# Performance work log

Measured on AMD Instinct MI355X. Metric: run time of the kernel, lower is better.

Reference implementation:

```python
import jax, jax.numpy as jnp
from jax import lax

D_MODEL = 2048
BATCH = 16
SEQ = 2048
DEPTH = 4
DEC_BATCH = 32
DEC_SEQ = 64
PAST_LEN = 2048

CHUNK = 64
N_A_LAYERS = DEPTH // 2
N_B_LAYERS = DEPTH - N_A_LAYERS
D_RNN = D_MODEL
RG_BLOCKS = 8
RG_BLOCK_W = D_RNN // RG_BLOCKS
CONV_W = 4
RG_C = 8.0
N_HEADS = 16
HEAD_DIM = D_MODEL // N_HEADS
LEFT_CHUNKS = 8
LEFT = LEFT_CHUNKS * CHUNK
BAND = LEFT + CHUNK
REL_CLIP = 128
D_FF = ((8 * D_MODEL // 3 + 255) // 256) * 256
EPS = 1e-6


def _rms_norm(x, g):
    xf = x.astype(jnp.float32)
    y = xf * lax.rsqrt(jnp.mean(xf * xf, axis=-1, keepdims=True) + EPS)
    return (y * g.astype(jnp.float32)).astype(x.dtype)


def _modulate(x, shift, scale):
    return x * (1 + scale[:, None, :]) + shift[:, None, :]


def _causal_conv(x, prev, w, b):
    if prev is None:
        prev = jnp.zeros((x.shape[0], CONV_W - 1, x.shape[2]), x.dtype)
    xp = jnp.concatenate([prev.astype(x.dtype), x], axis=1)
    S = x.shape[1]
    y = b + xp[:, 0:S] * w[0]
    for k in range(1, CONV_W):
        y = y + xp[:, k:k + S] * w[k]
    return y, xp[:, -(CONV_W - 1):]


def _lru_combine(left, right):
    a1, b1 = left
    a2, b2 = right
    return a1 * a2, a2 * b1 + b2


def _rg_lru(x, h0, w_a, b_a, w_i, b_i, lam, pos0):
    B, S, C = x.shape
    xb = x.reshape(B, S, RG_BLOCKS, RG_BLOCK_W)
    r = jax.nn.sigmoid(jnp.einsum('bsni,nij->bsnj', xb, w_a).reshape(B, S, C) + b_a)
    i = jax.nn.sigmoid(jnp.einsum('bsni,nij->bsnj', xb, w_i).reshape(B, S, C) + b_i)
    log_a = -RG_C * r.astype(jnp.float32) * jax.nn.softplus(-lam.astype(jnp.float32))
    a = jnp.exp(log_a)
    mult = jnp.sqrt(-jnp.expm1(2.0 * log_a))
    pos = pos0 + jnp.arange(S)
    mult = jnp.where((pos == 0)[None, :, None], 1.0, mult)
    u = mult * (i * x).astype(jnp.float32)
    a_cum, h = lax.associative_scan(_lru_combine, (a, u), axis=1)
    if h0 is not None:
        h = h + a_cum * h0.astype(jnp.float32)[:, None, :]
    return h.astype(x.dtype), h[:, -1]


def _recurrent_block(xn, conv_prev, h0, p, a, pos0):
    gate = jax.nn.gelu(xn @ p['rg_w_gate'][a])
    xb = xn @ p['rg_w_in'][a]
    xc, conv_new = _causal_conv(xb, conv_prev, p['rg_conv_w'][a], p['rg_conv_b'][a])
    h, h_last = _rg_lru(xc, h0, p['rg_w_a'][a], p['rg_b_a'][a], p['rg_w_i'][a], p['rg_b_i'][a],
                        p['rg_lambda'][a], pos0)
    return (h * gate) @ p['rg_w_out'][a], conv_new, h_last


def _band_attention(q, k_new, v_new, k_past, v_past, rel_table):
    B, S, H, Dh = q.shape
    n_chunks = -(-S // CHUNK)
    s_pad = n_chunks * CHUNK
    if k_past is not None:
        k_past = k_past[:, -LEFT:]
        v_past = v_past[:, -LEFT:]
    n_past = 0 if k_past is None else k_past.shape[1]

    def assemble(new, past):
        parts = [jnp.zeros((B, LEFT - n_past, H, Dh), new.dtype)]
        if past is not None:
            parts.append(past.astype(new.dtype))
        parts += [new, jnp.zeros((B, s_pad - S, H, Dh), new.dtype)]
        return jnp.concatenate(parts, axis=1)

    k_full = assemble(k_new, k_past)
    v_full = assemble(v_new, v_past)
    rows = jnp.arange(LEFT + s_pad)
    valid = (rows >= LEFT - n_past) & (rows < LEFT + S)
    q_blocks = jnp.pad(q, ((0, 0), (0, s_pad - S), (0, 0), (0, 0)))
    q_blocks = q_blocks.reshape(B, n_chunks, CHUNK, H, Dh).transpose(1, 0, 2, 3, 4)
    qi = jnp.arange(CHUNK)[:, None]
    kj = jnp.arange(BAND)[None, :]
    rel_idx = jnp.clip(LEFT + qi - kj, -REL_CLIP, REL_CLIP) + REL_CLIP
    bias = rel_table[rel_idx].astype(jnp.float32).transpose(2, 0, 1)
    scale = HEAD_DIM ** -0.5

    def one_chunk(args):
        qb, c = args
        start = c * CHUNK
        kb = lax.dynamic_slice_in_dim(k_full, start, BAND, axis=1)
        vb = lax.dynamic_slice_in_dim(v_full, start, BAND, axis=1)
        vmask = lax.dynamic_slice_in_dim(valid, start, BAND, axis=0)
        s = jnp.einsum('bqhd,bkhd->bhqk', qb, kb).astype(jnp.float32) * scale + bias
        s = jnp.where(vmask, s, -1e30)
        pr = jax.nn.softmax(s, axis=-1).astype(vb.dtype)
        return jnp.einsum('bhqk,bkhd->bqhd', pr, vb)

    out = lax.map(one_chunk, (q_blocks, jnp.arange(n_chunks)))
    return out.transpose(1, 0, 2, 3, 4).reshape(B, s_pad, H, Dh)[:, :S]


def _trunk(x, c, pos0, conv_state, rnn_state, k_cache, v_cache, p):
    B, S, _ = x.shape
    cs = jax.nn.silu(c)
    conv_out, rnn_out = [], []
    k_new = None
    v_new = None
    for layer in range(DEPTH):
        mod = cs @ p['ada_w'][layer] + p['ada_b'][layer]
        sh1, sc1, g1, sh2, sc2, g2 = jnp.split(mod, 6, axis=-1)
        if layer == N_A_LAYERS:
            kvn = _rms_norm(x, p['g_kv'])
            k_new = (kvn @ p['w_k']).reshape(B, S, N_HEADS, HEAD_DIM)
            v_new = (kvn @ p['w_v']).reshape(B, S, N_HEADS, HEAD_DIM)
        hn = _modulate(_rms_norm(x, p['g_mix'][layer]), sh1, sc1)
        if layer < N_A_LAYERS:
            cp = None if conv_state is None else conv_state[layer]
            h0 = None if rnn_state is None else rnn_state[layer]
            out, cst, hst = _recurrent_block(hn, cp, h0, p, layer, pos0)
            conv_out.append(cst)
            rnn_out.append(hst)
        else:
            bl = layer - N_A_LAYERS
            q = (hn @ p['w_q'][bl]).reshape(B, S, N_HEADS, HEAD_DIM)
            o = _band_attention(q, k_new, v_new, k_cache, v_cache, p['rel_bias'][bl])
            out = o.reshape(B, S, N_HEADS * HEAD_DIM) @ p['w_o'][bl]
        x = x + g1[:, None, :] * out
        hf = _modulate(_rms_norm(x, p['g_ffn'][layer]), sh2, sc2)
        ff = (jax.nn.silu(hf @ p['ffn_w1'][layer]) * (hf @ p['ffn_w3'][layer])) @ p['ffn_w2'][layer]
        x = x + g2[:, None, :] * ff
    y = _rms_norm(x, p['g_final'])
    return y, jnp.stack(conv_out), jnp.stack(rnn_out), k_new, v_new


def setup_inputs(seed: int = 0) -> dict:
    key = jax.random.key(seed)
    ks = iter(jax.random.split(key, 40))
    f32 = jnp.float32

    def nrm(shape, scale):
        return jax.random.normal(next(ks), shape, f32) * scale

    D = D_MODEL
    HHD = N_HEADS * HEAD_DIM
    l_cache = min(LEFT, PAST_LEN)
    u = jax.random.uniform(next(ks), (N_A_LAYERS, D_RNN), f32, 0.9, 0.999)
    a0 = u ** (1.0 / RG_C)
    rg_lambda = jnp.log(a0) - jnp.log1p(-a0)
    return {
        'x_prompt': nrm((BATCH, SEQ, D), 1.0),
        'x_sample': nrm((DEC_BATCH, DEC_SEQ, D), 1.0),
        'c_prompt': nrm((BATCH, D), 1.0),
        'c_sample': nrm((DEC_BATCH, D), 1.0),
        'state_conv': nrm((N_A_LAYERS, DEC_BATCH, CONV_W - 1, D_RNN), 1.0),
        'state_rnn': nrm((N_A_LAYERS, DEC_BATCH, D_RNN), 0.5),
        'cache_k': nrm((DEC_BATCH, l_cache, N_HEADS, HEAD_DIM), 1.0),
        'cache_v': nrm((DEC_BATCH, l_cache, N_HEADS, HEAD_DIM), 1.0),
        'ada_w': nrm((DEPTH, D, 6 * D), D ** -0.5),
        'ada_b': nrm((DEPTH, 6 * D), 0.02),
        'g_mix': 1.0 + nrm((DEPTH, D), 0.02),
        'g_ffn': 1.0 + nrm((DEPTH, D), 0.02),
        'rg_w_in': nrm((N_A_LAYERS, D, D_RNN), D ** -0.5),
        'rg_w_gate': nrm((N_A_LAYERS, D, D_RNN), D ** -0.5),
        'rg_conv_w': nrm((N_A_LAYERS, CONV_W, D_RNN), CONV_W ** -0.5),
        'rg_conv_b': nrm((N_A_LAYERS, D_RNN), 0.02),
        'rg_w_a': nrm((N_A_LAYERS, RG_BLOCKS, RG_BLOCK_W, RG_BLOCK_W), RG_BLOCK_W ** -0.5),
        'rg_b_a': nrm((N_A_LAYERS, D_RNN), 0.02),
        'rg_w_i': nrm((N_A_LAYERS, RG_BLOCKS, RG_BLOCK_W, RG_BLOCK_W), RG_BLOCK_W ** -0.5),
        'rg_b_i': nrm((N_A_LAYERS, D_RNN), 0.02),
        'rg_lambda': rg_lambda,
        'rg_w_out': nrm((N_A_LAYERS, D_RNN, D), D_RNN ** -0.5),
        'g_kv': 1.0 + nrm((D,), 0.02),
        'w_k': nrm((D, HHD), D ** -0.5),
        'w_v': nrm((D, HHD), D ** -0.5),
        'w_q': nrm((N_B_LAYERS, D, HHD), D ** -0.5),
        'w_o': nrm((N_B_LAYERS, HHD, D), HHD ** -0.5),
        'rel_bias': nrm((N_B_LAYERS, 2 * REL_CLIP + 1, N_HEADS), 0.5),
        'ffn_w1': nrm((DEPTH, D, D_FF), D ** -0.5),
        'ffn_w3': nrm((DEPTH, D, D_FF), D ** -0.5),
        'ffn_w2': nrm((DEPTH, D_FF, D), D_FF ** -0.5),
        'g_final': 1.0 + nrm((D,), 0.02),
    }


def reference(x_prompt, x_sample, c_prompt, c_sample, state_conv, state_rnn, cache_k, cache_v,
              ada_w, ada_b, g_mix, g_ffn, rg_w_in, rg_w_gate, rg_conv_w, rg_conv_b, rg_w_a, rg_b_a,
              rg_w_i, rg_b_i, rg_lambda, rg_w_out, g_kv, w_k, w_v, w_q, w_o, rel_bias,
              ffn_w1, ffn_w3, ffn_w2, g_final):
    p = {
        'ada_w': ada_w, 'ada_b': ada_b, 'g_mix': g_mix, 'g_ffn': g_ffn,
        'rg_w_in': rg_w_in, 'rg_w_gate': rg_w_gate, 'rg_conv_w': rg_conv_w, 'rg_conv_b': rg_conv_b,
        'rg_w_a': rg_w_a, 'rg_b_a': rg_b_a, 'rg_w_i': rg_w_i, 'rg_b_i': rg_b_i,
        'rg_lambda': rg_lambda, 'rg_w_out': rg_w_out, 'g_kv': g_kv, 'w_k': w_k, 'w_v': w_v,
        'w_q': w_q, 'w_o': w_o, 'rel_bias': rel_bias,
        'ffn_w1': ffn_w1, 'ffn_w3': ffn_w3, 'ffn_w2': ffn_w2, 'g_final': g_final,
    }
    y_prompt, conv_prompt, rnn_prompt, k_p, v_p = _trunk(x_prompt, c_prompt, 0, None, None, None, None, p)
    keep = min(LEFT, x_prompt.shape[1])
    k_prompt = k_p[:, -keep:]
    v_prompt = v_p[:, -keep:]
    y_sample, conv_sample, rnn_sample, k_sample, v_sample = _trunk(
        x_sample, c_sample, PAST_LEN, state_conv, state_rnn, cache_k, cache_v, p)
    return (y_prompt, y_sample, conv_prompt, rnn_prompt, k_prompt, v_prompt,
            conv_sample, rnn_sample, k_sample, v_sample)
```

## Files before the change

kernel.hip:

```cpp
#include <hip/hip_runtime.h>
#include <cstdio>
#include <cstdint>

typedef unsigned short bf16_t;
typedef short bf16x8 __attribute__((ext_vector_type(8)));
typedef float f32x4 __attribute__((ext_vector_type(4)));
typedef float f32x2 __attribute__((ext_vector_type(2)));
typedef unsigned u32x2 __attribute__((ext_vector_type(2)));
typedef unsigned u32x4 __attribute__((ext_vector_type(4)));
#define LAS __attribute__((address_space(3)))

constexpr int D = 2048, DFF = 5632, NH = 16, HD = 128;
constexpr int PB = 16, PS = 2048, SB = 32, SS = 64;
constexpr int TP = PB * PS;
constexpr int TS = SB * SS;
constexpr int T = TP + TS;
constexpr int NBB = PB + SB;
constexpr int MODW = 6 * D;
constexpr int LEFT = 512, BAND = 576, RELC = 128;
constexpr float EPS = 1e-6f;

constexpr size_t O_Y = 0;
constexpr int XPITCH = 2 * 2048;
constexpr size_t O_CONVP = (size_t)T * D;
// ... 1 lines not shown
constexpr size_t O_KP = O_RNNP + 2 * PB * D;
constexpr size_t O_VP = O_KP + (size_t)PB * LEFT * D;
constexpr size_t O_CONVS = O_VP + (size_t)PB * LEFT * D;
constexpr size_t O_RNNS = O_CONVS + 2 * SB * 3 * D;
constexpr size_t O_KS = O_RNNS + 2 * SB * D;
constexpr size_t O_VS = O_KS + (size_t)SB * SS * D;
constexpr size_t O_END = O_VS + (size_t)SB * SS * D;
static_assert(O_END == 114032640, "output size");

constexpr size_t MiB = 1u << 20;
constexpr size_t WS_CTL = 0, CTL_ZERO_BYTES = 1 * MiB;
constexpr size_t WS_MOD = 1 * MiB;
constexpr size_t WS_WGI = 10 * MiB;
constexpr size_t WS_WRGO = 42 * MiB;
constexpr size_t WS_WAI = 58 * MiB;
constexpr size_t WS_WKV = 62 * MiB;
constexpr size_t WS_WQ = 78 * MiB;
constexpr size_t WS_WO = 94 * MiB;
constexpr size_t WS_W13 = 110 * MiB;
constexpr size_t WS_W2 = 286 * MiB;
constexpr size_t WS_HN = 374 * MiB;
constexpr size_t WS_BA = 510 * MiB;
constexpr size_t WS_BB = 646 * MiB;
constexpr size_t WS_BC = 782 * MiB;
constexpr size_t WS_HID = 918 * MiB;
constexpr size_t WS_KS = 1292 * MiB;
constexpr size_t WS_VS = 1364 * MiB;
constexpr size_t WS_SSQ = 1454 * MiB;
constexpr size_t SSQ_BYTES = 9 * (size_t)34816 * 8;
constexpr size_t WS_GM = 1438 * MiB;
constexpr size_t WS_SHW = 1442 * MiB;
constexpr size_t SHW_GI = 0, SHW_Q = 2 * 48 * 4096, SHW_13 = SHW_Q + 2 * 48 * 2048;
constexpr size_t WS_END = 1458 * MiB;
constexpr int CW_BAR = 4096;

__device__ __forceinline__ float bf2f(bf16_t b) { return __uint_as_float(((unsigned)b) << 16); }
__device__ __forceinline__ unsigned f2bf(float f) { unsigned u = __float_as_uint(f); return (u + 0x7fffu + ((u >> 16) & 1u)) >> 16; }
__device__ __forceinline__ unsigned pk2(float lo, float hi) { return f2bf(lo) | (f2bf(hi) << 16); }
__device__ __forceinline__ int row_bb(int m) { return m < TP ? (m >> 11) : PB + ((m - TP) >> 6); }
__device__ __forceinline__ float fast_sigmoid(float x) { return __builtin_amdgcn_rcpf(1.0f + __expf(-x)); }
__device__ __forceinline__ f32x4 sigmoid4(const f32x4& x) { const f32x4 t = x * (-1.4426950408889634f); f32x4 e; e[0] = __builtin_amdgcn_exp2f(t[0]); e[1] = __builtin_amdgcn_exp2f(t[1]); e[2] = __builtin_amdgcn_exp2f(t[2]); e[3] = __builtin_amdgcn_exp2f(t[3]);
    const f32x4 d = e + 1.0f; f32x4 s; s[0] = __builtin_amdgcn_rcpf(d[0]); s[1] = __builtin_amdgcn_rcpf(d[1]); s[2] = __builtin_amdgcn_rcpf(d[2]); s[3] = __builtin_amdgcn_rcpf(d[3]); return s; }
__device__ __forceinline__ f32x4 gelu_tanh4(const f32x4& x) { const f32x4 u = (x * x * 0.044715f + 1.0f) * x * 1.5957691216057308f; return x * sigmoid4(u); }
__device__ __forceinline__ float gelu_tanh_fast(float x) { const float u = 1.5957691216057308f * (x + 0.044715f * x * x * x); return x * __builtin_amdgcn_rcpf(1.0f + __expf(-u)); }
#define LDS_WAIT() asm volatile("s_waitcnt lgkmcnt(0)" ::: "memory")
#define VM_WAIT() asm volatile("s_waitcnt vmcnt(0)" ::: "memory")

namespace pg8 {
#define PG8_LAS __attribute__((address_space(3)))
typedef unsigned short bf16_t;
typedef short bf16x8 __attribute__((ext_vector_type(8)));
typedef float f32x4 __attribute__((ext_vector_type(4)));
typedef unsigned u32x4 __attribute__((ext_vector_type(4)));
constexpr int BM = 256, BK = 64, HALF = 128, HTB = HALF * BK * 2  , STAGE_BYTES = 8 * HTB, NXCD = 8, WGM = 8;

__host__ __device__ __forceinline__ int lds_byte(int r, int c) { const int st = (r >> 4) * 2 + (c >> 5), rr = r & 15, cc = c & 31, ob = rr * 64 + cc * 2; return st * 1024 + (ob ^ (((ob >> 9) & 1) << 5)); }
__host__ __device__ __forceinline__ void stage_rc(int b, int& R, int& C) { const int st = b / 1024, sb = b % 1024, swz = sb ^ (((sb >> 9) & 1) << 5); R = (st >> 1) * 16 + swz / 64; C = (st & 1) * 32 + (swz % 64) / 2; }
__host__ __device__ __forceinline__ int perm32(int rho) { const int n = rho >> 4, i = rho & 15; return 8 * (i >> 2) + 4 * n + (i & 3); }

struct Unit { int pm, pn; };
struct Gemm { const bf16_t* A; const bf16_t* Bt; int M, N, K; };

template <int WG  > struct StaticOrderT {
    int nM, nN, nwg, G, c;
    __host__ __device__ void init(int M, int N, int G_, int c_) { nM = M / BM; nN = N / BM; nwg = nM * nN; G = G_; c = c_; }
    __host__ __device__ bool next(int i, Unit& u) const {
        const long L = (long)i * G + c; if (L >= nwg) return false;
        int wgid = (int)L; { const int q = nwg / NXCD, r = nwg % NXCD, xcd = wgid % NXCD, off = wgid / NXCD; wgid = (xcd < r ? xcd * (q + 1) : r * (q + 1) + (xcd - r) * q) + off; }
        const int nig = WG * nN, gid = wgid / nig, fm = gid * WG, gsz = (nM - fm) < WG ? (nM - fm) : WG;
        u.pm = fm + ((wgid % nig) % gsz); u.pn = (wgid % nig) / gsz; return true;
    }
    __device__ __forceinline__ void a_ready(const Unit&) const {}
    __device__ __forceinline__ void done(const Unit&) const {}
};
typedef StaticOrderT<WGM> StaticOrder;
#ifndef WG_GI
#define WG_GI 4
#endif
#ifndef WG_KV
#define WG_KV 4
#endif
#ifndef WG_Q
#define WG_Q 4
#endif
#ifndef WG_F13
#define WG_F13 4
#endif
#ifndef WG_R
#define WG_R 4
#endif
#ifndef WG_F2
#define WG_F2 4
#endif
typedef StaticOrderT<WG_GI> ORD_GI; typedef StaticOrderT<WG_KV> ORD_KV; typedef StaticOrderT<WG_Q> ORD_Q; typedef StaticOrderT<WG_F13> ORD_F13; typedef StaticOrderT<WG_R> ORD_R; typedef StaticOrderT<WG_F2> ORD_F2;
__device__ __forceinline__ unsigned cvt_pk_bf16(float lo, float hi) { unsigned r; asm volatile("v_cvt_pk_bf16_f32 %0, %1, %2" : "=v"(r) : "v"(lo), "v"(hi)); return r; }
typedef unsigned long long ssq_t;
constexpr float SSQ_SCALE = 65536.0f;
__device__ __forceinline__ ssq_t ssq_fix(float s) { return (ssq_t)(s * SSQ_SCALE + 0.5f); }
__device__ __forceinline__ float rstd_of(ssq_t ssq) { return __builtin_amdgcn_rsqf((float)ssq * (1.0f / (SSQ_SCALE * D)) + EPS); }
__device__ __forceinline__ u32x4 pack8(const f32x4& v0, const f32x4& v1) { u32x4 w; w.x = cvt_pk_bf16(v0[0], v0[1]); w.y = cvt_pk_bf16(v0[2], v0[3]); w.z = cvt_pk_bf16(v1[0], v1[1]); w.w = cvt_pk_bf16(v1[2], v1[3]); return w; }
__device__ __forceinline__ float sq4(const f32x4& o) { return (o[0] * o[0] + o[1] * o[1]) + (o[2] * o[2] + o[3] * o[3]); }

__device__ __forceinline__ void unpack8(const u32x4& w, f32x4& lo, f32x4& hi) {
    lo[0] = __uint_as_float(w.x << 16); lo[1] = __uint_as_float(w.x & 0xffff0000u); lo[2] = __uint_as_float(w.y << 16); lo[3] = __uint_as_float(w.y & 0xffff0000u);
    hi[0] = __uint_as_float(w.z << 16); hi[1] = __uint_as_float(w.z & 0xffff0000u); hi[2] = __uint_as_float(w.w << 16); hi[3] = __uint_as_float(w.w & 0xffff0000u); }
__device__ __forceinline__ void resid_body(const f32x4 (&acc)[2][2][4][2], int row0  , int col0  , int fq,
                                           bf16_t* __restrict__ x, const float* __restrict__ gvec, bf16_t* __restrict__ xg, const float* __restrict__ gm, bf16_t* __restrict__ xkv, const float* __restrict__ gkv, ssq_t* __restrict__ ssq) {
#pragma unroll
    for (int ai = 0; ai < 2; ++ai) { const int bb = row_bb(row0 + ai * HALF);
        f32x4 g[2][2], q[2][2]; u32x4 xw[4][2];
#pragma unroll
        for (int bj = 0; bj < 2; ++bj)
#pragma unroll
            for (int n = 0; n < 2; ++n) { g[bj][n] = *(const f32x4*)(gvec + (size_t)bb * MODW + col0 + bj * HALF + 4 * n); q[bj][n] = xg ? *(const f32x4*)(gm + (size_t)bb * D + col0 + bj * HALF + 4 * n) : (f32x4){0.f, 0.f, 0.f, 0.f}; }
#pragma unroll
        for (int m = 0; m < 4; ++m)
#pragma unroll
            for (int bj = 0; bj < 2; ++bj) xw[m][bj] = *(const u32x4*)(x + (size_t)(row0 + ai * HALF + m * 16) * XPITCH + col0 + bj * HALF);
        asm volatile("s_waitcnt vmcnt(0)" ::: "memory");
#pragma unroll
        for (int m = 0; m < 4; ++m) { const int row = row0 + ai * HALF + m * 16; float s = 0.f;
#pragma unroll
            for (int bj = 0; bj < 2; ++bj) { f32x4 o0, o1; unpack8(xw[m][bj], o0, o1); o0 = o0 + g[bj][0] * acc[ai][bj][m][0]; o1 = o1 + g[bj][1] * acc[ai][bj][m][1];
                const u32x4 pw = pack8(o0, o1); *(u32x4*)(x + (size_t)row * XPITCH + col0 + bj * HALF) = pw;
                unpack8(pw, o0, o1);
                s += sq4(o0) + sq4(o1);
                if (xg) *(u32x4*)(xg + (size_t)row * D + col0 + bj * HALF) = pack8(o0 * q[bj][0], o1 * q[bj][1]);
                if (xkv) *(u32x4*)(xkv + (size_t)row * D + col0 + bj * HALF) = pack8(o0 * *(const f32x4*)(gkv + col0 + bj * HALF), o1 * *(const f32x4*)(gkv + col0 + bj * HALF + 4)); }
            s += __int_as_float(__builtin_amdgcn_ds_swizzle(__float_as_int(s), 0x401f));
            { auto r2 = __builtin_amdgcn_permlane32_swap(__float_as_uint(s), __float_as_uint(s), false, false); s = __uint_as_float(r2[0]) + __uint_as_float(r2[1]); }
            if (fq == 0) __hip_atomic_fetch_add(ssq + row, ssq_fix(s), __ATOMIC_RELAXED, __HIP_MEMORY_SCOPE_AGENT); }
    }
}
struct EpiResidP {
    static constexpr bool PERM = true, AFTER_DRAIN = false;
    bf16_t* x; const float* gvec;
    bf16_t* xg; const float* gm;
    bf16_t* xkv; const float* gkv;
    ssq_t* ssq;
    __device__ __forceinline__ void operator()(const f32x4 (&acc)[2][2][4][2], const Unit& u, int wr, int wc, int fr, int fq) const {
        resid_body(acc, u.pm * BM + wr * 64 + fr, u.pn * BM + wc * 32 + 8 * fq, fq, x, gvec, xg, gm, xkv, gkv, ssq);
    }
};
__device__ __forceinline__ void gatein_body(const f32x4 (&acc)[2][2][4][2], int row0, int n0  , bool isx, bf16_t* __restrict__ gate, bf16_t* __restrict__ xb, float* __restrict__ convp, float* __restrict__ convs,
                                            const ssq_t* __restrict__ ssq, const float* __restrict__ shw) {
    const int col0 = n0 - (isx ? D : 0);
    ssq_t rs[2][4]; f32x4 sh[2][2][2];
#pragma unroll
    for (int ai = 0; ai < 2; ++ai) { const int bb = row_bb(row0 + ai * HALF);
#pragma unroll
        for (int m = 0; m < 4; ++m) rs[ai][m] = ssq[row0 + ai * HALF + m * 16];
#pragma unroll
        for (int bj = 0; bj < 2; ++bj)
#pragma unroll
            for (int n = 0; n < 2; ++n) sh[ai][bj][n] = *(const f32x4*)(shw + (size_t)bb * (2 * D) + n0 + bj * HALF + 4 * n); }
#pragma unroll
    for (int ai = 0; ai < 2; ++ai)
#pragma unroll
        for (int m = 0; m < 4; ++m) { const int row = row0 + ai * HALF + m * 16; const float r = rstd_of(rs[ai][m]);
            float* cdst = nullptr;
            if (isx) { if (row < TP) { const int b = row >> 11, t = row & (PS - 1); if (t >= PS - 3) cdst = convp + ((size_t)b * 3 + (t - (PS - 3))) * D; }
                       else { const int mm = row - TP, b = mm >> 6, t = mm & (SS - 1); if (t >= SS - 3) cdst = convs + ((size_t)b * 3 + (t - (SS - 3))) * D; } }
#pragma unroll
            for (int bj = 0; bj < 2; ++bj) { f32x4 v0 = acc[ai][bj][m][0] * r + sh[ai][bj][0], v1 = acc[ai][bj][m][1] * r + sh[ai][bj][1]; const int c = col0 + bj * HALF;
                if (!isx) {
                    v0 = gelu_tanh4(v0); v1 = gelu_tanh4(v1);
                    *(u32x4*)(gate + (size_t)row * D + c) = pack8(v0, v1);
                } else {
                    *(u32x4*)(xb + (size_t)row * D + c) = pack8(v0, v1);
                    if (cdst) { *(f32x4*)(cdst + c) = v0; *(f32x4*)(cdst + c + 4) = v1; }
                } } }
}
struct EpiGateInP {
    static constexpr bool PERM = true, AFTER_DRAIN = false;
    bf16_t* gate; bf16_t* xb; float* convp; float* convs; const ssq_t* ssq; const float* shw;
    __device__ __forceinline__ void operator()(const f32x4 (&acc)[2][2][4][2], const Unit& u, int wr, int wc, int fr, int fq) const {
        gatein_body(acc, u.pm * BM + wr * 64 + fr, u.pn * BM + wc * 32 + 8 * fq, u.pn >= 8, gate, xb, convp, convs, ssq, shw);
    }
};
__device__ __forceinline__ void ffn13_body(const f32x4 (&acc)[2][2][4][2], int row0, int n0, int hcol0, bf16_t* __restrict__ hid, const ssq_t* __restrict__ ssq, const float* __restrict__ shw) {
    ssq_t rs[2][4]; f32x4 sh[2][2][2];
#pragma unroll
    for (int ai = 0; ai < 2; ++ai) { const int bb = row_bb(row0 + ai * HALF);
#pragma unroll
        for (int m = 0; m < 4; ++m) rs[ai][m] = ssq[row0 + ai * HALF + m * 16];
#pragma unroll
        for (int bj = 0; bj < 2; ++bj)
#pragma unroll
            for (int n = 0; n < 2; ++n) sh[ai][bj][n] = *(const f32x4*)(shw + (size_t)bb * (2 * DFF) + n0 + bj * HALF + 4 * n); }
#pragma unroll
    for (int ai = 0; ai < 2; ++ai)
#pragma unroll
        for (int m = 0; m < 4; ++m) { const int row = row0 + ai * HALF + m * 16; const float r = rstd_of(rs[ai][m]);
            const f32x4 a0 = acc[ai][0][m][0] * r + sh[ai][0][0], a1 = acc[ai][0][m][1] * r + sh[ai][0][1], b0 = acc[ai][1][m][0] * r + sh[ai][1][0], b1 = acc[ai][1][m][1] * r + sh[ai][1][1];
            const f32x4 h0 = a0 * sigmoid4(a0) * b0, h1 = a1 * sigmoid4(a1) * b1;
            *(u32x4*)(hid + (size_t)row * DFF + hcol0) = pack8(h0, h1); }
}
struct EpiFfn13P {
    static constexpr bool PERM = true, AFTER_DRAIN = false;
    bf16_t* hid; const ssq_t* ssq; const float* shw;
    __device__ __forceinline__ void operator()(const f32x4 (&acc)[2][2][4][2], const Unit& u, int wr, int wc, int fr, int fq) const {
        ffn13_body(acc, u.pm * BM + wr * 64 + fr, u.pn * BM + wc * 32 + 8 * fq, u.pn * HALF + wc * 32 + 8 * fq, hid, ssq, shw);
    }
};
__device__ __forceinline__ void kv_body(const f32x4 (&acc)[2][2][4][2], int row0, int col0, bool isv, bf16_t* __restrict__ kvp  , bf16_t* __restrict__ kvs  , float* __restrict__ out, const ssq_t* __restrict__ ssq) {
    ssq_t rs[2][4];
#pragma unroll
    for (int ai = 0; ai < 2; ++ai)
#pragma unroll
        for (int m = 0; m < 4; ++m) rs[ai][m] = ssq[row0 + ai * HALF + m * 16];
#pragma unroll
    for (int ai = 0; ai < 2; ++ai)
#pragma unroll
        for (int m = 0; m < 4; ++m) { const int row = row0 + ai * HALF + m * 16; const float r = rstd_of(rs[ai][m]);
            float* fdst = nullptr; bf16_t* dst;
            if (row < TP) { const int b = row >> 11, t = row & (PS - 1); dst = kvp + (size_t)row * D; if (t >= PS - LEFT) fdst = out + (isv ? O_VP : O_KP) + ((size_t)b * LEFT + (t - (PS - LEFT))) * D; }
            else { const int mm = row - TP, b = mm >> 6, t = mm & (SS - 1); dst = kvs + ((size_t)b * BAND + LEFT + t) * D; fdst = out + (isv ? O_VS : O_KS) + (size_t)mm * D; }
#pragma unroll
            for (int bj = 0; bj < 2; ++bj) { const f32x4 v0 = acc[ai][bj][m][0] * r, v1 = acc[ai][bj][m][1] * r; const int c = col0 + bj * HALF;
                *(u32x4*)(dst + c) = pack8(v0, v1);
                if (fdst) { *(f32x4*)(fdst + c) = v0; *(f32x4*)(fdst + c + 4) = v1; } } }
}
struct EpiKVP {
    static constexpr bool PERM = true, AFTER_DRAIN = false;
    bf16_t* kb; bf16_t* vb; bf16_t* ks; bf16_t* vs; float* out; const ssq_t* ssq;
    __device__ __forceinline__ void operator()(const f32x4 (&acc)[2][2][4][2], const Unit& u, int wr, int wc, int fr, int fq) const {
        const bool isv = u.pn >= 8;
        kv_body(acc, u.pm * BM + wr * 64 + fr, (isv ? u.pn - 8 : u.pn) * BM + wc * 32 + 8 * fq, isv, isv ? vb : kb, isv ? vs : ks, out, ssq);
    }
};
__device__ __forceinline__ void q_body(const f32x4 (&acc)[2][2][4][2], int row0, int col0, bf16_t* __restrict__ q, const ssq_t* __restrict__ ssq, const float* __restrict__ shw) {
    ssq_t rs[2][4]; f32x4 sh[2][2][2];
#pragma unroll
    for (int ai = 0; ai < 2; ++ai) { const int bb = row_bb(row0 + ai * HALF);
#pragma unroll
        for (int m = 0; m < 4; ++m) rs[ai][m] = ssq[row0 + ai * HALF + m * 16];
#pragma unroll
        for (int bj = 0; bj < 2; ++bj)
#pragma unroll
            for (int n = 0; n < 2; ++n) sh[ai][bj][n] = *(const f32x4*)(shw + (size_t)bb * D + col0 + bj * HALF + 4 * n); }
#pragma unroll
    for (int ai = 0; ai < 2; ++ai)
#pragma unroll
        for (int m = 0; m < 4; ++m) { const int row = row0 + ai * HALF + m * 16; const float r = rstd_of(rs[ai][m]);
#pragma unroll
            for (int bj = 0; bj < 2; ++bj) *(u32x4*)(q + (size_t)row * D + col0 + bj * HALF) = pack8(acc[ai][bj][m][0] * r + sh[ai][bj][0], acc[ai][bj][m][1] * r + sh[ai][bj][1]); }
}
struct EpiNull {
    static constexpr bool PERM = true, AFTER_DRAIN = false;
    __device__ __forceinline__ void operator()(const f32x4 (&acc)[2][2][4][2], const Unit& u, int wr, int wc, int fr, int fq) const {
#pragma unroll
        for (int ai = 0; ai < 2; ++ai)
#pragma unroll
            for (int bj = 0; bj < 2; ++bj) asm volatile("" :: "v"(acc[ai][bj][0][0]), "v"(acc[ai][bj][0][1]), "v"(acc[ai][bj][1][0]), "v"(acc[ai][bj][1][1]), "v"(acc[ai][bj][2][0]), "v"(acc[ai][bj][2][1]), "v"(acc[ai][bj][3][0]), "v"(acc[ai][bj][3][1])); }
};
struct EpiQP {
    static constexpr bool PERM = true, AFTER_DRAIN = false;
    bf16_t* q; const ssq_t* ssq; const float* shw;
    __device__ __forceinline__ void operator()(const f32x4 (&acc)[2][2][4][2], const Unit& u, int wr, int wc, int fr, int fq) const {
        q_body(acc, u.pm * BM + wr * 64 + fr, u.pn * BM + wc * 32 + 8 * fq, q, ssq, shw);
    }
};

template <class Epi, class Sched, bool ALIGN_EPI = false, bool SP2 = false, int AUXA = 0, int AUXB = 0  >
__device__ __forceinline__ void gemm_phase(PG8_LAS unsigned char* lds, const Gemm g, const Sched& S, const Epi& E, int tid_in) {
    int tid_ = tid_in; asm volatile("" : "+v"(tid_));
    const int tid = tid_, wid = __builtin_amdgcn_readfirstlane(tid >> 6), lane = tid & 63, wr = wid >> 2, wc = wid & 3, fr = lane & 15, fq = lane >> 4;
    const int K = g.K, nt = K / BK;
    unsigned voffA[2], voffB[2];
#pragma unroll
    for (int i = 0; i < 2; ++i) { int R, C; stage_rc(tid * 16 + i * 8192, R, C); const int Rb = Epi::PERM ? ((R & ~31) + perm32(R & 31)) : R;
        voffA[i] = (unsigned)(R * K + C) * 2u; voffB[i] = (unsigned)(Rb * K + C) * 2u; }
    const size_t kstep = (size_t)(BK * 2);
    const size_t hstep = (size_t)HALF * K * 2;
    const size_t tstep = 2 * hstep;
    const unsigned ldsw = (unsigned)wid * 1024u;
    const int aoff = lds_byte(wr * 64 + fr, fq * 8), boff = lds_byte(wc * 32 + fr, fq * 8);
#define PG8_SA(b, h) (((b) * 2 + (h)) * HTB)
#define PG8_SB(b, h) ((4 + (b) * 2 + (h)) * HTB)
    constexpr int AUX_voffA = AUXA, AUX_voffB = AUXB;
#define PG8_STAGE(bufoff, gbase, voff) do { _Pragma("unroll") for (int _i = 0; _i < 2; ++_i) \
        __builtin_amdgcn_global_load_lds((const unsigned*)((const char*)(gbase) + (voff)[_i]), (PG8_LAS unsigned*)(lds + (bufoff) + ldsw + _i * 8192), 16, 0, AUX_##voff); } while (0)
#define PG8_LDA(dst, b, h) do { _Pragma("unroll") for (int m = 0; m < 4; ++m) _Pragma("unroll") for (int k = 0; k < 2; ++k) dst[m][k] = *(const PG8_LAS bf16x8*)(lds + PG8_SA(b, h) + aoff + m * 2048 + k * 1024); } while (0)
#define PG8_LDB(dst, b, h) do { _Pragma("unroll") for (int n = 0; n < 2; ++n) _Pragma("unroll") for (int k = 0; k < 2; ++k) dst[n][k] = *(const PG8_LAS bf16x8*)(lds + PG8_SB(b, h) + boff + n * 2048 + k * 1024); } while (0)
#define PG8_MMA(ai, bj, At, Bt) do { __builtin_amdgcn_s_setprio(1); _Pragma("unroll") for (int m = 0; m < 4; ++m) _Pragma("unroll") for (int n = 0; n < 2; ++n) _Pragma("unroll") for (int k = 0; k < 2; ++k) \
        acc[ai][bj][m][n] = __builtin_amdgcn_mfma_f32_16x16x32_bf16(Bt[n][k], At[m][k], acc[ai][bj][m][n], 0, 0, 0); __builtin_amdgcn_s_setprio(0); } while (0)
#define PG8_WAIT_V(n) asm volatile("s_waitcnt vmcnt(" #n ")" ::: "memory")
#define PG8_WAIT_L(n) asm volatile("s_waitcnt lgkmcnt(" #n ")" ::: "memory")
#define PG8_BAR __builtin_amdgcn_s_barrier()
#define PG8_SCHED __builtin_amdgcn_sched_barrier(0)
    Unit cur, nxt; int ui = 0;
    if (!S.next(0, cur)) return;
    f32x4 acc[2][2][4][2];
#pragma unroll
    for (int a = 0; a < 2; ++a)
#pragma unroll
        for (int b = 0; b < 2; ++b)
#pragma unroll
            for (int m = 0; m < 4; ++m)
#pragma unroll
                for (int n = 0; n < 2; ++n) acc[a][b][m][n] = (f32x4){0.f, 0.f, 0.f, 0.f};
    bf16x8 At[4][2], B0[2][2], B1[2][2];
    const char* cA = (const char*)g.A + (size_t)cur.pm * tstep; const char* cB = (const char*)g.Bt + (size_t)cur.pn * tstep;
    S.a_ready(cur);
    if constexpr (SP2) {
        PG8_STAGE(PG8_SB(0, 0), cB, voffB); PG8_STAGE(PG8_SB(0, 1), cB + hstep, voffB); PG8_STAGE(PG8_SA(0, 0), cA, voffA); PG8_STAGE(PG8_SA(0, 1), cA + hstep, voffA);
        if (wr == 1) PG8_BAR;
        PG8_WAIT_V(2); PG8_BAR;
        PG8_STAGE(PG8_SB(1, 0), cB + kstep, voffB); PG8_STAGE(PG8_SA(1, 0), cA + kstep, voffA); PG8_STAGE(PG8_SB(1, 1), cB + hstep + kstep, voffB);
        PG8_WAIT_V(6); PG8_BAR;
    } else {
        PG8_STAGE(PG8_SB(0, 0), cB, voffB); PG8_STAGE(PG8_SA(0, 0), cA, voffA); PG8_STAGE(PG8_SB(0, 1), cB + hstep, voffB); PG8_STAGE(PG8_SA(0, 1), cA + hstep, voffA);
        if (wr == 1) PG8_BAR;
        PG8_WAIT_V(4); PG8_BAR;
        PG8_STAGE(PG8_SB(1, 0), cB + kstep, voffB); PG8_STAGE(PG8_SA(1, 0), cA + kstep, voffA); PG8_STAGE(PG8_SB(1, 1), cB + hstep + kstep, voffB);
        PG8_WAIT_V(6); PG8_BAR;
    }
    for (;;) {
        const bool has_next = S.next(ui + 1, nxt);
        const char* nA = has_next ? (const char*)g.A + (size_t)nxt.pm * tstep : cA; const char* nB = has_next ? (const char*)g.Bt + (size_t)nxt.pn * tstep : cB;
        for (int t = 0; t < nt; t += 2) {
            const bool last = (t == nt - 2);
            const char* a1 = cA + (size_t)(t + 1) * kstep;
            const char* a2 = last ? nA : cA + (size_t)(t + 2) * kstep; const char* b2 = last ? nB : cB + (size_t)(t + 2) * kstep;
            const char* a3 = a2 + kstep; const char* b3 = b2 + kstep;
            if (last && has_next) S.a_ready(nxt);
            if constexpr (SP2) {
            PG8_LDB(B0, 0, 0); PG8_LDB(B1, 0, 1); PG8_SCHED; PG8_LDA(At, 0, 0); PG8_STAGE(PG8_SA(1, 1), a1 + hstep, voffA);
            PG8_WAIT_V(8); PG8_WAIT_L(0); PG8_BAR; PG8_MMA(0, 0, At, B0); PG8_MMA(0, 1, At, B1); PG8_BAR; PG8_SCHED;
            PG8_LDA(At, 0, 1); PG8_STAGE(PG8_SB(0, 0), b2, voffB); PG8_STAGE(PG8_SB(0, 1), b2 + hstep, voffB); PG8_STAGE(PG8_SA(0, 0), a2, voffA);
            PG8_WAIT_V(8); PG8_WAIT_L(0); PG8_BAR; PG8_MMA(1, 0, At, B0); PG8_MMA(1, 1, At, B1); PG8_BAR; PG8_SCHED;
            PG8_LDB(B0, 1, 0); PG8_LDB(B1, 1, 1); PG8_SCHED; PG8_LDA(At, 1, 0); PG8_STAGE(PG8_SA(0, 1), a2 + hstep, voffA);
            PG8_WAIT_V(8); PG8_WAIT_L(0); PG8_BAR; PG8_MMA(0, 0, At, B0); PG8_MMA(0, 1, At, B1); PG8_BAR; PG8_SCHED;
            PG8_LDA(At, 1, 1); PG8_STAGE(PG8_SB(1, 0), b3, voffB); PG8_STAGE(PG8_SB(1, 1), b3 + hstep, voffB); PG8_STAGE(PG8_SA(1, 0), a3, voffA);
            PG8_WAIT_V(8); PG8_WAIT_L(0); PG8_BAR; PG8_MMA(1, 0, At, B0); PG8_MMA(1, 1, At, B1); PG8_BAR; PG8_SCHED;
            } else {
            PG8_LDB(B0, 0, 0); PG8_SCHED; PG8_LDA(At, 0, 0); PG8_STAGE(PG8_SA(1, 1), a1 + hstep, voffA);
            PG8_WAIT_L(8); PG8_BAR; PG8_WAIT_L(0); PG8_MMA(0, 0, At, B0); PG8_BAR; PG8_SCHED;
            PG8_LDB(B1, 0, 1); PG8_STAGE(PG8_SB(0, 0), b2, voffB);
            PG8_BAR; PG8_WAIT_L(0); PG8_MMA(0, 1, At, B1); PG8_BAR;
            PG8_LDA(At, 0, 1); PG8_STAGE(PG8_SA(0, 0), a2, voffA);
            PG8_BAR; PG8_WAIT_L(0); PG8_MMA(1, 0, At, B0); PG8_BAR; PG8_SCHED;
            PG8_STAGE(PG8_SB(0, 1), b2 + hstep, voffB);
            PG8_WAIT_V(6); PG8_BAR; PG8_MMA(1, 1, At, B1); PG8_BAR;
            PG8_LDB(B0, 1, 0); PG8_SCHED; PG8_LDA(At, 1, 0); PG8_STAGE(PG8_SA(0, 1), a2 + hstep, voffA);
            PG8_WAIT_L(8); PG8_BAR; PG8_WAIT_L(0); PG8_MMA(0, 0, At, B0); PG8_BAR; PG8_SCHED;
            PG8_LDB(B1, 1, 1); PG8_STAGE(PG8_SB(1, 0), b3, voffB);
            PG8_BAR; PG8_WAIT_L(0); PG8_MMA(0, 1, At, B1); PG8_BAR;
            PG8_LDA(At, 1, 1); PG8_STAGE(PG8_SA(1, 0), a3, voffA);
            PG8_BAR; PG8_WAIT_L(0); PG8_MMA(1, 0, At, B0); PG8_BAR; PG8_SCHED;
            PG8_STAGE(PG8_SB(1, 1), b3 + hstep, voffB);
            PG8_WAIT_V(6); PG8_BAR; PG8_MMA(1, 1, At, B1); PG8_BAR;
            }
        }
        if constexpr (ALIGN_EPI) { if (wr == 0) PG8_BAR; }
        if constexpr (!Epi::AFTER_DRAIN) { E(acc, cur, wr, wc, fr, fq); S.done(cur); }
        if (!has_next) break;
#pragma unroll
        for (int a = 0; a < 2; ++a)
#pragma unroll
            for (int b = 0; b < 2; ++b)
#pragma unroll
                for (int m = 0; m < 4; ++m)
#pragma unroll
                    for (int n = 0; n < 2; ++n) acc[a][b][m][n] = (f32x4){0.f, 0.f, 0.f, 0.f};
        cur = nxt; cA = nA; cB = nB; ++ui;
        if constexpr (ALIGN_EPI) { if (wr == 1) PG8_BAR; }
    }
    PG8_WAIT_V(0);
    if constexpr (!ALIGN_EPI) { if (wr == 0) PG8_BAR; }
    PG8_BAR;
    if constexpr (Epi::AFTER_DRAIN) { E.fused(acc, cur, wr, wc, fr, fq, lds, wid, lane); S.done(cur); }
#undef PG8_SA
#undef PG8_SB
#undef PG8_STAGE
#undef PG8_LDA
#undef PG8_LDB
#undef PG8_MMA
#undef PG8_WAIT_V
#undef PG8_WAIT_L
#undef PG8_BAR
#undef PG8_SCHED
}
}
#undef LAS
#define LAS __attribute__((address_space(3)))
#define XB_TMO      128
#define XB_XCNT(j)  (256  + 64 * (j))
#define XB_XSUB(j)  (1280 + 64 * (j))
// ... 283 lines not shown
            float h = Ae * H + Be; H = At * H + Bt;
#pragma unroll
            for (int rgi = 0; rgi < 4; ++rgi) { h = acc[m][0][rgi] * h + acc[m][1][rgi]; acc[m][1][rgi] = h; } }
#pragma unroll
        for (int m = 0; m < 4; ++m)
#pragma unroll
            for (int rgi = 0; rgi < 4; ++rgi) { bf16_t* gp = GT + (16 * m + 4 * fq + rgi) * GP + 16 * wid + fr; *gp = (bf16_t)f2bf(acc[m][1][rgi] * bf2f(*gp)); }
        if (!more && fq == 0) rnn_out[ch] = H;
        __syncthreads();
#pragma unroll
        for (int i = 0; i < 2; ++i) { const int p = tid + 512 * i, row = p >> 4, pc = p & 15; *(u32x4*)(hgo + (mc + row) * D + gcol + 8 * pc) = *(const u32x4*)(GT + row * GP + 8 * pc); }
        __syncthreads();
        if (more) {
#pragma unroll
            for (int i = 0; i < 5; ++i) { const int p = t2 + 512 * i; if (p < 67 * 32) *reinterpret_cast<bf16x8*>(XB + (p >> 5) * XP + 8 * (p & 31)) = px[i]; }
#pragma unroll
            for (int i = 0; i < 2; ++i) { const int p = t2 + 512 * i; *reinterpret_cast<bf16x8*>(GT + (p >> 4) * GP + 8 * (p & 15)) = pg[i]; }
            __syncthreads(); }
    }
    __syncthreads();
}

__device__ __forceinline__ void rglru_phase(char* lds, const bf16_t* xb, const bf16_t* gin, bf16_t* hgo, const bf16_t* wai, const float* cw, const float* cb, const float* b_a, const float* b_i, const float* lam,
                                            const float* sconv, const float* srnn, float* rnnp, float* rnns, int vcu, int G, int tid) {
    for (int uu = vcu; uu < (PB + SB) * 16; uu += G) { const bool samp = uu >= PB * 16; const int u = samp ? uu - PB * 16 : uu; const int b = u >> 4, n = (u >> 1) & 7, hf = u & 1;
        rg_unit(lds, xb, gin, hgo, wai + (size_t)n * 512 * 256, cw, cb, b_a, b_i, lam, samp ? sconv + (size_t)b * 3 * D : nullptr, samp ? srnn + (size_t)b * D : nullptr, (samp ? rnns : rnnp) + (size_t)b * D,
                samp ? (size_t)TP + (size_t)b * SS : (size_t)b * PS, samp ? 1 : PS / 64, n * 256, hf, !samp, tid); }
}
}

constexpr int NWAVES = 8;
constexpr int RING_BYTES = 139264;
constexpr int MISC_OFF = RING_BYTES + 320;
constexpr int LDS_BYTES = 147456;
using pg8::bf16_t;

__device__ __forceinline__ float lane_xor_f(float v, int lane4) { return __int_as_float(__builtin_amdgcn_ds_bpermute(lane4, __float_as_int(v))); }
__device__ __forceinline__ float wave_sum(float v, int lane) {
#pragma unroll
    for (int o = 1; o < 64; o <<= 1) v += lane_xor_f(v, (lane ^ o) << 2);
    return v;
}
__device__ __forceinline__ float wave_max(float v, int lane) {
#pragma unroll
    for (int o = 1; o < 64; o <<= 1) v = fmaxf(v, lane_xor_f(v, (lane ^ o) << 2));
    return v;
}

struct Args { const float* in[32]; float* out; unsigned char* ws; };
typedef const __attribute__((address_space(4))) unsigned char* kaptr_t;
__device__ __forceinline__ kaptr_t ka_fresh() { kaptr_t ka = (kaptr_t)__builtin_amdgcn_kernarg_segment_ptr(); asm volatile("" : "+s"(ka)); return ka; }
__device__ __forceinline__ const float* arg_in(kaptr_t ka, int i) { return *(const float* const __attribute__((address_space(4)))*)(ka + 8 * i); }
__device__ __forceinline__ float* arg_out(kaptr_t ka) { return *(float* const __attribute__((address_space(4)))*)(ka + 8 * 32); }
__device__ __forceinline__ unsigned char* arg_ws(kaptr_t ka) { return *(unsigned char* const __attribute__((address_space(4)))*)(ka + 8 * 33); }
#define GAS __attribute__((address_space(1)))
struct TItem { const GAS float* W; GAS bf16_t* WT; int K, N, mode, off, item; };
__device__ __forceinline__ void t_load(const TItem& t, float (&v)[32], int lane) {
    const int nblk = t.N / 32, kb = t.item / nblk, nb = t.item % nblk; const GAS float* p = t.W + (size_t)(64 * kb + (lane >> 5)) * t.N + 32 * nb + (lane & 31);
#pragma unroll
    for (int i = 0; i < 32; ++i) v[i] = p[(size_t)(2 * i) * t.N];
}
__device__ __forceinline__ void t_finish(const TItem& t, const float (&v)[32], LAS float* scr, int lane) {
    const int nblk = t.N / 32, kb = t.item / nblk, nb = t.item % nblk, k0 = 64 * kb, n0 = 32 * nb;
#pragma unroll
    for (int i = 0; i < 32; ++i) scr[(2 * i + (lane >> 5)) * 33 + (lane & 31)] = v[i];
    LDS_WAIT(); asm volatile("" ::: "memory");
    const int c = lane & 7;
// ... 281 lines not shown
```

Before: 13.24 ms.

## Prefetch GEMM epilogue norm statistics and shift vectors into LDS via async DMA

At the start of each GEMM tile, the per-row sum-of-squares values and the per-sequence adaLN shift vectors the epilogue needs are now issued as global_load_lds DMA into a double-buffered LDS area. The gate-in, FFN13, KV and Q epilogues then read them from LDS instead of global memory. This aims to hide the epilogue's scattered global loads behind the main MMA loop. In exchange the LDS allocation grows, which may reduce occupancy, and it relies on the ordering of the DMA relative to the existing waits and barriers.

```diff
diff --git a/kernel.hip b/kernel.hip
--- a/kernel.hip
+++ b/kernel.hip
@@ -57,6 +57,7 @@
 constexpr size_t WS_SHW = 1442 * MiB;
 constexpr size_t SHW_GI = 0, SHW_Q = 2 * 48 * 4096, SHW_13 = SHW_Q + 2 * 48 * 2048;
 constexpr size_t WS_END = 1458 * MiB;
+constexpr int EPI_LDS_OFF = 139264 + 2048, EPI_LDS_HALF = 6144;
 constexpr int CW_BAR = 4096;
 
 __device__ __forceinline__ float bf2f(bf16_t b) { return __uint_as_float(((unsigned)b) << 16); }
@@ -123,6 +124,13 @@
 constexpr float SSQ_SCALE = 65536.0f;
 __device__ __forceinline__ ssq_t ssq_fix(float s) { return (ssq_t)(s * SSQ_SCALE + 0.5f); }
 __device__ __forceinline__ float rstd_of(ssq_t ssq) { return __builtin_amdgcn_rsqf((float)ssq * (1.0f / (SSQ_SCALE * D)) + EPS); }
+__device__ __forceinline__ void dma1k(const void* gsrc_lane, PG8_LAS unsigned char* dst_wave) { __builtin_amdgcn_global_load_lds((const unsigned*)gsrc_lane, (PG8_LAS unsigned*)dst_wave, 16, 0, 0); }
+__device__ __forceinline__ void prefetch_norm(PG8_LAS unsigned char* area, const ssq_t* ssq, const float* shw, int shw_pitch, int pm, int pn, int wid, int lane) {
+    if (wid < 2) dma1k(ssq + (size_t)pm * BM + wid * 128 + 2 * lane, area + wid * 1024);
+    else if (wid < 6 && shw) { const int k = wid - 2, bb = row_bb(pm * BM + (k >> 1) * HALF + (k & 1) * 64); dma1k(shw + (size_t)bb * shw_pitch + pn * BM + 4 * lane, area + 2048 + k * 1024); }
+}
+__device__ __forceinline__ ssq_t lds_ssq(PG8_LAS unsigned char* area, int lrow) { return *(const PG8_LAS ssq_t*)(area + lrow * 8); }
+__device__ __forceinline__ f32x4 lds_shw(PG8_LAS unsigned char* area, int k, int lcol) { return *(const PG8_LAS f32x4*)(area + 2048 + k * 1024 + lcol * 4); }
 __device__ __forceinline__ u32x4 pack8(const f32x4& v0, const f32x4& v1) { u32x4 w; w.x = cvt_pk_bf16(v0[0], v0[1]); w.y = cvt_pk_bf16(v0[2], v0[3]); w.z = cvt_pk_bf16(v1[0], v1[1]); w.w = cvt_pk_bf16(v1[2], v1[3]); return w; }
 __device__ __forceinline__ float sq4(const f32x4& o) { return (o[0] * o[0] + o[1] * o[1]) + (o[2] * o[2] + o[3] * o[3]); }
 
@@ -163,22 +171,23 @@
     bf16_t* xg; const float* gm;
     bf16_t* xkv; const float* gkv;
     ssq_t* ssq;
-    __device__ __forceinline__ void operator()(const f32x4 (&acc)[2][2][4][2], const Unit& u, int wr, int wc, int fr, int fq) const {
+    __device__ __forceinline__ void prefetch(PG8_LAS unsigned char*, const Unit&, int, int) const {}
+    __device__ __forceinline__ void operator()(const f32x4 (&acc)[2][2][4][2], const Unit& u, int wr, int wc, int fr, int fq, PG8_LAS unsigned char*) const {
         resid_body(acc, u.pm * BM + wr * 64 + fr, u.pn * BM + wc * 32 + 8 * fq, fq, x, gvec, xg, gm, xkv, gkv, ssq);
     }
 };
 __device__ __forceinline__ void gatein_body(const f32x4 (&acc)[2][2][4][2], int row0, int n0  , bool isx, bf16_t* __restrict__ gate, bf16_t* __restrict__ xb, float* __restrict__ convp, float* __restrict__ convs,
-                                            const ssq_t* __restrict__ ssq, const float* __restrict__ shw) {
+                                            PG8_LAS unsigned char* area, int lrow0  , int lcol0  , int wr) {
     const int col0 = n0 - (isx ? D : 0);
     ssq_t rs[2][4]; f32x4 sh[2][2][2];
 #pragma unroll
-    for (int ai = 0; ai < 2; ++ai) { const int bb = row_bb(row0 + ai * HALF);
-#pragma unroll
-        for (int m = 0; m < 4; ++m) rs[ai][m] = ssq[row0 + ai * HALF + m * 16];
+    for (int ai = 0; ai < 2; ++ai) {
+#pragma unroll
+        for (int m = 0; m < 4; ++m) rs[ai][m] = lds_ssq(area, lrow0 + ai * HALF + m * 16);
 #pragma unroll
         for (int bj = 0; bj < 2; ++bj)
 #pragma unroll
-            for (int n = 0; n < 2; ++n) sh[ai][bj][n] = *(const f32x4*)(shw + (size_t)bb * (2 * D) + n0 + bj * HALF + 4 * n); }
+            for (int n = 0; n < 2; ++n) sh[ai][bj][n] = lds_shw(area, ai * 2 + wr, lcol0 + bj * HALF + 4 * n); }
 #pragma unroll
     for (int ai = 0; ai < 2; ++ai)
 #pragma unroll
@@ -199,20 +208,21 @@
 struct EpiGateInP {
     static constexpr bool PERM = true, AFTER_DRAIN = false;
     bf16_t* gate; bf16_t* xb; float* convp; float* convs; const ssq_t* ssq; const float* shw;
-    __device__ __forceinline__ void operator()(const f32x4 (&acc)[2][2][4][2], const Unit& u, int wr, int wc, int fr, int fq) const {
-        gatein_body(acc, u.pm * BM + wr * 64 + fr, u.pn * BM + wc * 32 + 8 * fq, u.pn >= 8, gate, xb, convp, convs, ssq, shw);
+    __device__ __forceinline__ void prefetch(PG8_LAS unsigned char* area, const Unit& u, int wid, int lane) const { prefetch_norm(area, ssq, shw, 2 * D, u.pm, u.pn, wid, lane); }
+    __device__ __forceinline__ void operator()(const f32x4 (&acc)[2][2][4][2], const Unit& u, int wr, int wc, int fr, int fq, PG8_LAS unsigned char* area) const {
+        gatein_body(acc, u.pm * BM + wr * 64 + fr, u.pn * BM + wc * 32 + 8 * fq, u.pn >= 8, gate, xb, convp, convs, area, wr * 64 + fr, wc * 32 + 8 * fq, wr);
     }
 };
-__device__ __forceinline__ void ffn13_body(const f32x4 (&acc)[2][2][4][2], int row0, int n0, int hcol0, bf16_t* __restrict__ hid, const ssq_t* __restrict__ ssq, const float* __restrict__ shw) {
+__device__ __forceinline__ void ffn13_body(const f32x4 (&acc)[2][2][4][2], int row0, int hcol0, bf16_t* __restrict__ hid, PG8_LAS unsigned char* area, int lrow0, int lcol0, int wr) {
     ssq_t rs[2][4]; f32x4 sh[2][2][2];
 #pragma unroll
-    for (int ai = 0; ai < 2; ++ai) { const int bb = row_bb(row0 + ai * HALF);
-#pragma unroll
-        for (int m = 0; m < 4; ++m) rs[ai][m] = ssq[row0 + ai * HALF + m * 16];
+    for (int ai = 0; ai < 2; ++ai) {
+#pragma unroll
+        for (int m = 0; m < 4; ++m) rs[ai][m] = lds_ssq(area, lrow0 + ai * HALF + m * 16);
 #pragma unroll
         for (int bj = 0; bj < 2; ++bj)
 #pragma unroll
-            for (int n = 0; n < 2; ++n) sh[ai][bj][n] = *(const f32x4*)(shw + (size_t)bb * (2 * DFF) + n0 + bj * HALF + 4 * n); }
+            for (int n = 0; n < 2; ++n) sh[ai][bj][n] = lds_shw(area, ai * 2 + wr, lcol0 + bj * HALF + 4 * n); }
 #pragma unroll
     for (int ai = 0; ai < 2; ++ai)
 #pragma unroll
@@ -224,16 +234,17 @@
 struct EpiFfn13P {
     static constexpr bool PERM = true, AFTER_DRAIN = false;
     bf16_t* hid; const ssq_t* ssq; const float* shw;
-    __device__ __forceinline__ void operator()(const f32x4 (&acc)[2][2][4][2], const Unit& u, int wr, int wc, int fr, int fq) const {
-        ffn13_body(acc, u.pm * BM + wr * 64 + fr, u.pn * BM + wc * 32 + 8 * fq, u.pn * HALF + wc * 32 + 8 * fq, hid, ssq, shw);
+    __device__ __forceinline__ void prefetch(PG8_LAS unsigned char* area, const Unit& u, int wid, int lane) const { prefetch_norm(area, ssq, shw, 2 * DFF, u.pm, u.pn, wid, lane); }
+    __device__ __forceinline__ void operator()(const f32x4 (&acc)[2][2][4][2], const Unit& u, int wr, int wc, int fr, int fq, PG8_LAS unsigned char* area) const {
+        ffn13_body(acc, u.pm * BM + wr * 64 + fr, u.pn * HALF + wc * 32 + 8 * fq, hid, area, wr * 64 + fr, wc * 32 + 8 * fq, wr);
     }
 };
-__device__ __forceinline__ void kv_body(const f32x4 (&acc)[2][2][4][2], int row0, int col0, bool isv, bf16_t* __restrict__ kvp  , bf16_t* __restrict__ kvs  , float* __restrict__ out, const ssq_t* __restrict__ ssq) {
+__device__ __forceinline__ void kv_body(const f32x4 (&acc)[2][2][4][2], int row0, int col0, bool isv, bf16_t* __restrict__ kvp  , bf16_t* __restrict__ kvs  , float* __restrict__ out, PG8_LAS unsigned char* area, int lrow0) {
     ssq_t rs[2][4];
 #pragma unroll
     for (int ai = 0; ai < 2; ++ai)
 #pragma unroll
-        for (int m = 0; m < 4; ++m) rs[ai][m] = ssq[row0 + ai * HALF + m * 16];
+        for (int m = 0; m < 4; ++m) rs[ai][m] = lds_ssq(area, lrow0 + ai * HALF + m * 16);
 #pragma unroll
     for (int ai = 0; ai < 2; ++ai)
 #pragma unroll
@@ -249,21 +260,22 @@
 struct EpiKVP {
     static constexpr bool PERM = true, AFTER_DRAIN = false;
     bf16_t* kb; bf16_t* vb; bf16_t* ks; bf16_t* vs; float* out; const ssq_t* ssq;
-    __device__ __forceinline__ void operator()(const f32x4 (&acc)[2][2][4][2], const Unit& u, int wr, int wc, int fr, int fq) const {
+    __device__ __forceinline__ void prefetch(PG8_LAS unsigned char* area, const Unit& u, int wid, int lane) const { prefetch_norm(area, ssq, nullptr, 0, u.pm, u.pn, wid, lane); }
+    __device__ __forceinline__ void operator()(const f32x4 (&acc)[2][2][4][2], const Unit& u, int wr, int wc, int fr, int fq, PG8_LAS unsigned char* area) const {
         const bool isv = u.pn >= 8;
-        kv_body(acc, u.pm * BM + wr * 64 + fr, (isv ? u.pn - 8 : u.pn) * BM + wc * 32 + 8 * fq, isv, isv ? vb : kb, isv ? vs : ks, out, ssq);
+        kv_body(acc, u.pm * BM + wr * 64 + fr, (isv ? u.pn - 8 : u.pn) * BM + wc * 32 + 8 * fq, isv, isv ? vb : kb, isv ? vs : ks, out, area, wr * 64 + fr);
     }
 };
-__device__ __forceinline__ void q_body(const f32x4 (&acc)[2][2][4][2], int row0, int col0, bf16_t* __restrict__ q, const ssq_t* __restrict__ ssq, const float* __restrict__ shw) {
+__device__ __forceinline__ void q_body(const f32x4 (&acc)[2][2][4][2], int row0, int col0, bf16_t* __restrict__ q, PG8_LAS unsigned char* area, int lrow0, int lcol0, int wr) {
     ssq_t rs[2][4]; f32x4 sh[2][2][2];
 #pragma unroll
-    for (int ai = 0; ai < 2; ++ai) { const int bb = row_bb(row0 + ai * HALF);
-#pragma unroll
-        for (int m = 0; m < 4; ++m) rs[ai][m] = ssq[row0 + ai * HALF + m * 16];
+    for (int ai = 0; ai < 2; ++ai) {
+#pragma unroll
+        for (int m = 0; m < 4; ++m) rs[ai][m] = lds_ssq(area, lrow0 + ai * HALF + m * 16);
 #pragma unroll
         for (int bj = 0; bj < 2; ++bj)
 #pragma unroll
-            for (int n = 0; n < 2; ++n) sh[ai][bj][n] = *(const f32x4*)(shw + (size_t)bb * D + col0 + bj * HALF + 4 * n); }
+            for (int n = 0; n < 2; ++n) sh[ai][bj][n] = lds_shw(area, ai * 2 + wr, lcol0 + bj * HALF + 4 * n); }
 #pragma unroll
     for (int ai = 0; ai < 2; ++ai)
 #pragma unroll
@@ -271,19 +283,12 @@
 #pragma unroll
             for (int bj = 0; bj < 2; ++bj) *(u32x4*)(q + (size_t)row * D + col0 + bj * HALF) = pack8(acc[ai][bj][m][0] * r + sh[ai][bj][0], acc[ai][bj][m][1] * r + sh[ai][bj][1]); }
 }
-struct EpiNull {
-    static constexpr bool PERM = true, AFTER_DRAIN = false;
-    __device__ __forceinline__ void operator()(const f32x4 (&acc)[2][2][4][2], const Unit& u, int wr, int wc, int fr, int fq) const {
-#pragma unroll
-        for (int ai = 0; ai < 2; ++ai)
-#pragma unroll
-            for (int bj = 0; bj < 2; ++bj) asm volatile("" :: "v"(acc[ai][bj][0][0]), "v"(acc[ai][bj][0][1]), "v"(acc[ai][bj][1][0]), "v"(acc[ai][bj][1][1]), "v"(acc[ai][bj][2][0]), "v"(acc[ai][bj][2][1]), "v"(acc[ai][bj][3][0]), "v"(acc[ai][bj][3][1])); }
-};
 struct EpiQP {
     static constexpr bool PERM = true, AFTER_DRAIN = false;
     bf16_t* q; const ssq_t* ssq; const float* shw;
-    __device__ __forceinline__ void operator()(const f32x4 (&acc)[2][2][4][2], const Unit& u, int wr, int wc, int fr, int fq) const {
-        q_body(acc, u.pm * BM + wr * 64 + fr, u.pn * BM + wc * 32 + 8 * fq, q, ssq, shw);
+    __device__ __forceinline__ void prefetch(PG8_LAS unsigned char* area, const Unit& u, int wid, int lane) const { prefetch_norm(area, ssq, shw, D, u.pm, u.pn, wid, lane); }
+    __device__ __forceinline__ void operator()(const f32x4 (&acc)[2][2][4][2], const Unit& u, int wr, int wc, int fr, int fq, PG8_LAS unsigned char* area) const {
+        q_body(acc, u.pm * BM + wr * 64 + fr, u.pn * BM + wc * 32 + 8 * fq, q, area, wr * 64 + fr, wc * 32 + 8 * fq, wr);
     }
 };
 
@@ -344,6 +349,8 @@
     for (;;) {
         const bool has_next = S.next(ui + 1, nxt);
         const char* nA = has_next ? (const char*)g.A + (size_t)nxt.pm * tstep : cA; const char* nB = has_next ? (const char*)g.Bt + (size_t)nxt.pn * tstep : cB;
+        PG8_LAS unsigned char* epi_lds = lds + EPI_LDS_OFF + (ui & 1) * EPI_LDS_HALF;
+        E.prefetch(epi_lds, cur, wid, lane);
         for (int t = 0; t < nt; t += 2) {
             const bool last = (t == nt - 2);
             const char* a1 = cA + (size_t)(t + 1) * kstep;
@@ -379,7 +386,7 @@
             }
         }
         if constexpr (ALIGN_EPI) { if (wr == 0) PG8_BAR; }
-        if constexpr (!Epi::AFTER_DRAIN) { E(acc, cur, wr, wc, fr, fq); S.done(cur); }
+        if constexpr (!Epi::AFTER_DRAIN) { E(acc, cur, wr, wc, fr, fq, epi_lds); S.done(cur); }
         if (!has_next) break;
 #pragma unroll
         for (int a = 0; a < 2; ++a)
@@ -729,7 +736,8 @@
 constexpr int NWAVES = 8;
 constexpr int RING_BYTES = 139264;
 constexpr int MISC_OFF = RING_BYTES + 320;
-constexpr int LDS_BYTES = 147456;
+constexpr int LDS_BYTES = 155648;
+static_assert(EPI_LDS_OFF >= MISC_OFF + 256 && EPI_LDS_OFF + 2 * EPI_LDS_HALF <= LDS_BYTES, "epilogue prefetch area inside the LDS allocation");
 using pg8::bf16_t;
 
 __device__ __forceinline__ float lane_xor_f(float v, int lane4) { return __int_as_float(__builtin_amdgcn_ds_bpermute(lane4, __float_as_int(v))); }
```

Result: no change. 13.18 ms (-0.5%).
